# Optimization experiments

Hardware: AMD Instinct MI355X
Metric: run time of the kernel (lower is better)

The kernel has to match this reference:

```python
import jax, jax.numpy as jnp
from jax import lax

D_MODEL = 2048
BATCH = 2
SEQ = 16384
DEPTH = 4

MLA_HEADS = 6
MLA_Q_RANK = 512
MLA_KV_RANK = 256
MLA_NOPE = 128
MLA_ROPE = 64
MLA_V = 128
GLA_HEADS = 4
GLA_DK = 64
GLA_DV = 128
GLA_GATE_RANK = 16
GLA_TAU = 16.0
GLA_CHUNK = 64
DSWA_GROUPS = ((128, 1), (512, 4), (2048, 16))
DSWA_HEADS_PER_GROUP = 2
DSWA_HEADS = 6
DSWA_HEAD_DIM = 128
D_FF = 128 * ((8 * D_MODEL // 3 + 127) // 128)
ROPE_THETA = 10000.0
ALIBI_MAX_EXP = 8.0
Q_BLOCK = 128
NORM_EPS = 1e-6
NEG_INF = -1e30
IN_SPLITS = (MLA_Q_RANK, MLA_KV_RANK, MLA_ROPE,
             GLA_HEADS * GLA_DK, GLA_HEADS * GLA_DK, GLA_HEADS * GLA_DV, GLA_GATE_RANK, GLA_HEADS * GLA_DV,
             DSWA_HEADS * DSWA_HEAD_DIM, DSWA_HEADS * DSWA_HEAD_DIM, DSWA_HEADS * DSWA_HEAD_DIM,
             D_MODEL, D_MODEL, D_MODEL)
D_IN = sum(IN_SPLITS)


def rms_norm(x, g):
    xf = x.astype(jnp.float32)
    y = xf * lax.rsqrt(jnp.mean(xf * xf, axis=-1, keepdims=True) + NORM_EPS)
    return (y * g.astype(jnp.float32)).astype(x.dtype)


def swiglu(h, w_gate, w_up, w_down):
    return (jax.nn.silu(h @ w_gate) * (h @ w_up)) @ w_down


def split_columns(u):
    idx, acc = [], 0
    for s in IN_SPLITS[:-1]:
        acc += s
        idx.append(acc)
    return jnp.split(u, idx, axis=-1)


def apply_rope(x, positions):
    half = x.shape[-1] // 2
    inv_freq = ROPE_THETA ** (-jnp.arange(half, dtype=jnp.float32) / half)
    ang = positions.astype(jnp.float32)[..., None] * inv_freq
    cos = jnp.cos(ang)[:, :, None, :]
    sin = jnp.sin(ang)[:, :, None, :]
    xf = x.astype(jnp.float32)
    x1, x2 = xf[..., :half], xf[..., half:]
    return jnp.concatenate([x1 * cos - x2 * sin, x1 * sin + x2 * cos], axis=-1).astype(x.dtype)


def causal_dense_attention(q, k, v, scale):
    B, S, H, Dk = q.shape
    Dv = v.shape[-1]
    nb = S // Q_BLOCK
    qb = q.reshape(B, nb, Q_BLOCK, H, Dk).transpose(1, 0, 3, 2, 4)
    kt = k.transpose(0, 2, 1, 3)
    vt = v.transpose(0, 2, 1, 3)
    key_pos = jnp.arange(S)

    def one_block(args):
        i, q_blk = args
        s = jnp.einsum('bhqd,bhkd->bhqk', q_blk, kt, preferred_element_type=jnp.float32) * scale
        q_pos = i * Q_BLOCK + jnp.arange(Q_BLOCK)
        s = jnp.where(key_pos[None, :] <= q_pos[:, None], s, NEG_INF)
        p = jax.nn.softmax(s, axis=-1)
        return jnp.einsum('bhqk,bhkd->bhqd', p.astype(v.dtype), vt)

    out = lax.map(one_block, (jnp.arange(nb), qb))
    return out.transpose(1, 0, 3, 2, 4).reshape(B, S, H, Dv)


def mla_attention(c_q, c_kv, k_rope, positions, g_cq, g_ckv, w_uq, w_ukv, g_q, g_k):
    B, S, _ = c_q.shape
    c_q = rms_norm(c_q, g_cq)
    c_kv = rms_norm(c_kv, g_ckv)
    q = (c_q @ w_uq).reshape(B, S, MLA_HEADS, MLA_NOPE + MLA_ROPE)
    kv = (c_kv @ w_ukv).reshape(B, S, MLA_HEADS, MLA_NOPE + MLA_V)
    k_nope, v = kv[..., :MLA_NOPE], kv[..., MLA_NOPE:]
    k = jnp.concatenate([k_nope, jnp.broadcast_to(k_rope[:, :, None, :], (B, S, MLA_HEADS, MLA_ROPE))], axis=-1)
    q = rms_norm(q, g_q)
    k = rms_norm(k, g_k)
    q = jnp.concatenate([q[..., :MLA_NOPE], apply_rope(q[..., MLA_NOPE:], positions)], axis=-1)
    k = jnp.concatenate([k[..., :MLA_NOPE], apply_rope(k[..., MLA_NOPE:], positions)], axis=-1)
    out = causal_dense_attention(q, k, v, (MLA_NOPE + MLA_ROPE) ** -0.5)
    return out.reshape(B, S, MLA_HEADS * MLA_V)


def gla_mixer(q, k, v, gate_lr, r, w_gate2, b_gate2, g_o):
    B, S, _ = q.shape
    H, DK, DV, C = GLA_HEADS, GLA_DK, GLA_DV, GLA_CHUNK
    n = S // C
    log_a = jax.nn.log_sigmoid((gate_lr @ w_gate2 + b_gate2).astype(jnp.float32)) / GLA_TAU

    def chunks(t, d):
        return t.astype(jnp.float32).reshape(B, n, C, H, d).transpose(1, 0, 3, 2, 4)

    qc = chunks(q, DK) * (DK ** -0.5)
    kc, vc, ac = chunks(k, DK), chunks(v, DV), chunks(log_a, DK)
    causal = jnp.tril(jnp.ones((C, C), dtype=bool))[:, :, None]

    def step(state, inp):
        qi, ki, vi, ai = inp
        b = jnp.cumsum(ai, axis=-2)
        diff = b[:, :, :, None, :] - b[:, :, None, :, :]
        decay = jnp.exp(jnp.where(causal, diff, -jnp.inf))
        attn = jnp.einsum('bhtd,bhsd,bhtsd->bhts', qi, ki, decay)
        o = attn @ vi + jnp.einsum('bhtd,bhde->bhte', qi * jnp.exp(b), state)
        b_end = b[:, :, -1:, :]
        new_state = jnp.exp(b_end[:, :, 0, :])[..., None] * state + jnp.einsum('bhsd,bhse->bhde', ki * jnp.exp(b_end - b), vi)
        return new_state, o

    state0 = jnp.zeros((B, H, DK, DV), jnp.float32)
    _, o = lax.scan(step, state0, (qc, kc, vc, ac))
    o = o.transpose(1, 0, 3, 2, 4).reshape(B, S, H, DV)
    o = rms_norm(o, g_o).reshape(B, S, H * DV)
    return (o * jax.nn.silu(r.astype(jnp.float32))).astype(v.dtype)


def dilated_group_attention(q, k, v, slopes, window, dilation):
    B, S, H, D = q.shape
    w = window // dilation
    nblk = -(-S // window)
    s_pad = nblk * window

    def to_blocks(t):
        t = jnp.pad(t, ((0, 0), (0, s_pad - S), (0, 0), (0, 0)))
        return t.reshape(B, nblk, w, dilation, H, D)

    def with_prev(t):
        prev = jnp.pad(t[:, :-1], ((0, 0), (1, 0), (0, 0), (0, 0), (0, 0), (0, 0)))
        return jnp.concatenate([prev, t], axis=2)

    qb = to_blocks(q)
    kk = with_prev(to_blocks(k))
    vv = with_prev(to_blocks(v))
    scores = jnp.einsum('bnirhd,bnjrhd->bnrhij', qb, kk, preferred_element_type=jnp.float32) * (D ** -0.5)
    i = jnp.arange(w)[:, None]
    j = jnp.arange(2 * w)[None, :]
    steps = w + i - j
    blk = jnp.arange(nblk)[:, None, None]
    valid = (steps >= 0) & (steps <= w) & ((blk > 0) | (j >= w))
    bias = -slopes.astype(jnp.float32)[:, None, None] * (steps * dilation).astype(jnp.float32)
    scores = jnp.where(valid[None, :, None, None], scores + bias[None, None, None], NEG_INF)
    lse = jax.nn.logsumexp(scores, axis=-1)
    probs = jnp.exp(scores - lse[..., None])
    out = jnp.einsum('bnrhij,bnjrhd->bnirhd', probs.astype(v.dtype), vv)
    out = out.reshape(B, s_pad, H, D)[:, :S]
    lse = lse.transpose(0, 1, 4, 2, 3).reshape(B, s_pad, H)[:, :S]
    return out, lse


def dilated_swa_mixer(q, k, v, g_q, g_k):
    B, S, _ = q.shape
    q = rms_norm(q.reshape(B, S, DSWA_HEADS, DSWA_HEAD_DIM), g_q)
    k = rms_norm(k.reshape(B, S, DSWA_HEADS, DSWA_HEAD_DIM), g_k)
    v = v.reshape(B, S, DSWA_HEADS, DSWA_HEAD_DIM)
    slopes = 2.0 ** (-ALIBI_MAX_EXP * jnp.arange(1, DSWA_HEADS + 1, dtype=jnp.float32) / DSWA_HEADS)
    outs, lses = [], []
    for gi, (window, dilation) in enumerate(DSWA_GROUPS):
        sl = slice(gi * DSWA_HEADS_PER_GROUP, (gi + 1) * DSWA_HEADS_PER_GROUP)
        o, l = dilated_group_attention(q[:, :, sl], k[:, :, sl], v[:, :, sl], slopes[sl], window, dilation)
        outs.append(o)
        lses.append(l)
    wts = jax.nn.softmax(jnp.stack(lses, axis=0), axis=0)
    y = jnp.einsum('gbsh,gbshd->bshd', wts.astype(v.dtype), jnp.stack(outs, axis=0))
    return y.reshape(B, S, DSWA_HEADS_PER_GROUP * DSWA_HEAD_DIM)


def setup_inputs(seed: int = 0) -> dict:
    key = jax.random.key(seed)
    ks = jax.random.split(key, 32)

    def w(k, fan_in, fan_out):
        return jax.random.normal(k, (DEPTH, fan_in, fan_out), jnp.float32) * (fan_in ** -0.5)

    def gain(k, n):
        return 1.0 + 0.02 * jax.random.normal(k, (DEPTH, n), jnp.float32)

    x = jax.random.normal(ks[0], (BATCH, SEQ, D_MODEL), jnp.float32)
    offsets = jax.random.randint(ks[1], (BATCH, 1), 0, 4096, dtype=jnp.int32)
    positions = (offsets + jnp.arange(SEQ, dtype=jnp.int32)[None, :]).astype(jnp.int32)
    return {
        'x': x,
        'positions': positions,
        'ffn1_norm': gain(ks[2], D_MODEL),
        'ffn1_w_gate': w(ks[3], D_MODEL, D_FF),
        'ffn1_w_up': w(ks[4], D_MODEL, D_FF),
        'ffn1_w_down': w(ks[5], D_FF, D_MODEL),
        'mix_norm': gain(ks[6], D_MODEL),
        'w_in': w(ks[7], D_MODEL, D_IN),
        'mla_cq_norm': gain(ks[8], MLA_Q_RANK),
        'mla_ckv_norm': gain(ks[9], MLA_KV_RANK),
        'mla_w_uq': w(ks[10], MLA_Q_RANK, MLA_HEADS * (MLA_NOPE + MLA_ROPE)),
        'mla_w_ukv': w(ks[11], MLA_KV_RANK, MLA_HEADS * (MLA_NOPE + MLA_V)),
        'mla_q_norm': gain(ks[12], MLA_NOPE + MLA_ROPE),
        'mla_k_norm': gain(ks[13], MLA_NOPE + MLA_ROPE),
        'gla_w_gate2': w(ks[14], GLA_GATE_RANK, GLA_HEADS * GLA_DK),
        'gla_b_gate2': 0.1 * jax.random.normal(ks[15], (DEPTH, GLA_HEADS * GLA_DK), jnp.float32),
        'gla_o_norm': gain(ks[16], GLA_DV),
        'dswa_q_norm': gain(ks[17], DSWA_HEAD_DIM),
        'dswa_k_norm': gain(ks[18], DSWA_HEAD_DIM),
        'w_branch_a': w(ks[19], MLA_HEADS * MLA_V, D_MODEL),
        'w_branch_b': w(ks[20], GLA_HEADS * GLA_DV, D_MODEL),
        'w_branch_c': w(ks[21], DSWA_HEADS_PER_GROUP * DSWA_HEAD_DIM, D_MODEL),
        'w_out': w(ks[22], D_MODEL, D_MODEL),
        'ffn2_norm': gain(ks[23], D_MODEL),
        'ffn2_w_gate': w(ks[24], D_MODEL, D_FF),
        'ffn2_w_up': w(ks[25], D_MODEL, D_FF),
        'ffn2_w_down': w(ks[26], D_FF, D_MODEL),
    }


def reference(x, positions, ffn1_norm, ffn1_w_gate, ffn1_w_up, ffn1_w_down, mix_norm, w_in,
              mla_cq_norm, mla_ckv_norm, mla_w_uq, mla_w_ukv, mla_q_norm, mla_k_norm,
              gla_w_gate2, gla_b_gate2, gla_o_norm, dswa_q_norm, dswa_k_norm,
              w_branch_a, w_branch_b, w_branch_c, w_out,
              ffn2_norm, ffn2_w_gate, ffn2_w_up, ffn2_w_down):
    for l in range(DEPTH):
        x = x + 0.5 * swiglu(rms_norm(x, ffn1_norm[l]), ffn1_w_gate[l], ffn1_w_up[l], ffn1_w_down[l])
        h = rms_norm(x, mix_norm[l])
        (c_q, c_kv, k_rope, q_b, k_b, v_b, gate_lr, r_b,
         q_c, k_c, v_c, g_a, g_b, g_c) = split_columns(h @ w_in[l])
        y_a = mla_attention(c_q, c_kv, k_rope, positions, mla_cq_norm[l], mla_ckv_norm[l],
                            mla_w_uq[l], mla_w_ukv[l], mla_q_norm[l], mla_k_norm[l])
        y_b = gla_mixer(q_b, k_b, v_b, gate_lr, r_b, gla_w_gate2[l], gla_b_gate2[l], gla_o_norm[l])
        y_c = dilated_swa_mixer(q_c, k_c, v_c, dswa_q_norm[l], dswa_k_norm[l])
        merged = (jax.nn.sigmoid(g_a) * (y_a @ w_branch_a[l])
                  + jax.nn.sigmoid(g_b) * (y_b @ w_branch_b[l])
                  + jax.nn.sigmoid(g_c) * (y_c @ w_branch_c[l]))
        x = x + merged @ w_out[l]
        x = x + 0.5 * swiglu(rms_norm(x, ffn2_norm[l]), ffn2_w_gate[l], ffn2_w_up[l], ffn2_w_down[l])
    return x
```

## Files before the change

kernel.hip:

```cpp
#include <hip/hip_runtime.h>
#include <cstdio>
#include <cstdint>

#ifndef PG8_ASM_STAGE
#define PG8_ASM_STAGE 0
#endif
#ifndef MK_SINGLE
#define MK_SINGLE 1
#endif

__device__ __forceinline__ int lane_id_v() { int x; asm volatile("v_mbcnt_lo_u32_b32 %0, -1, 0\n\tv_mbcnt_hi_u32_b32 %0, -1, %0" : "=v"(x)); return x; }
namespace pg8 {
#define PG8_LAS __attribute__((address_space(3)))
typedef unsigned short bf16_t;
typedef short bf16x8 __attribute__((ext_vector_type(8)));
typedef float f32x4 __attribute__((ext_vector_type(4)));
typedef unsigned u32x4 __attribute__((ext_vector_type(4)));
constexpr int BM = 256, BK = 64, HALF = 128, HTB = HALF * BK * 2  , STAGE_BYTES = 8 * HTB, NXCD = 8, WGM = 8;

__host__ __device__ __forceinline__ int lds_byte(int r, int c) { const int st = (r >> 4) * 2 + (c >> 5), rr = r & 15, cc = c & 31, ob = rr * 64 + cc * 2; return st * 1024 + (ob ^ (((ob >> 9) & 1) << 5)); }
__host__ __device__ __forceinline__ void stage_rc(int b, int& R, int& C) { const int st = b / 1024, sb = b % 1024, swz = sb ^ (((sb >> 9) & 1) << 5); R = (st >> 1) * 16 + swz / 64; C = (st & 1) * 32 + (swz % 64) / 2; }
__host__ __device__ __forceinline__ int perm32(int rho) { const int n = rho >> 4, i = rho & 15; return 8 * (i >> 2) + 4 * n + (i & 3); }

struct Unit { int pm, pn; };
// ... 195 lines not shown
                    ss += ((v0[0] * v0[0] + v0[1] * v0[1]) + (v0[2] * v0[2] + v0[3] * v0[3])) + ((v1[0] * v1[0] + v1[1] * v1[1]) + (v1[2] * v1[2] + v1[3] * v1[3]));
                    *(u32x4*)(xb + off) = pack8(v0, v1); }
                ss += __shfl_xor(ss, 16); ss += __shfl_xor(ss, 32);
                if (fq == 0) ssq[(size_t)row * 32 + u.pn * 4 + wc] = ss; }
            asm volatile("" ::: "memory"); }
    }
};
struct EpiWin {
    static constexpr bool PERM = true, AFTER_DRAIN = false;
    const float* ssq; bf16_t* u1; bf16_t* u2; int ld1, ld2;
    __device__ __forceinline__ void operator()(const f32x4 (&acc)[2][2][4][2], const Unit& u, int wr, int wc, int fr, int fq) const {
        const int row0 = u.pm * BM + wr * 64 + fr; const int mode = u.pn < 17 ? 0 : (u.pn < 19 ? 1 : 2);
        bf16_t* dst = mode == 2 ? u2 : u1; const int ld = mode == 2 ? ld2 : ld1; const int col0 = (mode == 2 ? (u.pn - 19) : u.pn) * BM + wc * 32 + 8 * fq;
        float rsv[2][4];
#pragma unroll
        for (int ai = 0; ai < 2; ++ai)
#pragma unroll
            for (int m = 0; m < 4; ++m) rsv[ai][m] = row_rstd(ssq, row0 + ai * HALF + m * 16, fq);
#pragma unroll
        for (int ai = 0; ai < 2; ++ai)
#pragma unroll
            for (int m = 0; m < 4; ++m) { const int row = row0 + ai * HALF + m * 16; const float rs = rsv[ai][m];
#pragma unroll
                for (int bj = 0; bj < 2; ++bj) { f32x4 v0 = acc[ai][bj][m][0] * rs, v1 = acc[ai][bj][m][1] * rs;
                    if (mode == 1) {
#pragma unroll
                        for (int j = 0; j < 4; ++j) { v0[j] = v0[j] * fsigmoid(v0[j]); v1[j] = v1[j] * fsigmoid(v1[j]); } }
                    else if (mode == 2) {
#pragma unroll
                        for (int j = 0; j < 4; ++j) { v0[j] = fsigmoid(v0[j]); v1[j] = fsigmoid(v1[j]); } }
                    *(u32x4*)(dst + (size_t)row * ld + col0 + bj * HALF) = pack8(v0, v1); } }
    }
};
struct EpiF32 {
    static constexpr bool PERM = false, AFTER_DRAIN = false;
    float* C; int ldc;
    __device__ __forceinline__ void operator()(const f32x4 (&acc)[2][2][4][2], const Unit& u, int wr, int wc, int fr, int fq) const {
        const int row0 = u.pm * BM + wr * 64 + fr, col0 = u.pn * BM + wc * 32 + 4 * fq;
#pragma unroll
        for (int ai = 0; ai < 2; ++ai)
#pragma unroll
            for (int m = 0; m < 4; ++m) { float* rowp = C + (size_t)(row0 + ai * HALF + m * 16) * ldc + col0;
#pragma unroll
                for (int bj = 0; bj < 2; ++bj)
#pragma unroll
                    for (int n = 0; n < 2; ++n) *(f32x4*)(rowp + bj * HALF + n * 16) = acc[ai][bj][m][n]; }
    }
};
template <int MODE> struct EpiMerge {
    static constexpr bool PERM = true, AFTER_DRAIN = false;
    const bf16_t* gate; int ldg; float* m32; bf16_t* mb;
    __device__ __forceinline__ void operator()(const f32x4 (&acc)[2][2][4][2], const Unit& u, int wr, int wc, int fr, int fq) const {
        const int row0 = u.pm * BM + wr * 64 + fr, col0 = u.pn * BM + wc * 32 + 8 * fq;
#pragma unroll
        for (int ai = 0; ai < 2; ++ai)
#pragma unroll
            for (int mp = 0; mp < 2; ++mp) {
                u32x4 gw[2][2]; f32x4 mv[2][2][2];
#pragma unroll
                for (int mi = 0; mi < 2; ++mi)
#pragma unroll
                    for (int bj = 0; bj < 2; ++bj) { const int row = row0 + ai * HALF + (2 * mp + mi) * 16, col = col0 + bj * HALF; const size_t off = (size_t)row * 2048 + col;
                        gw[mi][bj] = *(const u32x4*)(gate + (size_t)row * ldg + col);
                        if (MODE >= 1) { mv[mi][bj][0] = *(const f32x4*)(m32 + off); mv[mi][bj][1] = *(const f32x4*)(m32 + off + 4); } }
#pragma unroll
                for (int mi = 0; mi < 2; ++mi)
// ... 137 lines not shown
        pv_tile(o, vb0 + buf * SHM_V, pa0, pa1, pa2, pa3);
    }
    if (hi == 0) li_l[r32] = l_reg; LDS_WAIT();
    float rli[16];
#pragma unroll
    for (int r = 0; r < 16; ++r) rli[r] = __builtin_amdgcn_rcpf(li_l[(r & 3) + 8 * (r >> 2) + 4 * hi]);
    bf16_t* Ow = u.O + (size_t)(wid * 32) * u.opitch;
#pragma unroll
    for (int r = 0; r < 16; ++r) { const int orow = (r & 3) + 8 * (r >> 2) + 4 * hi;
#pragma unroll
        for (int d0 = 0; d0 < 4; ++d0) { const float v = o[d0][r] * rli[r]; const float vn = __shfl_xor(v, 1);
            if ((r32 & 1) == 0) *(unsigned*)(Ow + (size_t)orow * u.opitch + d0 * 32 + r32) = cvtpk(v, vn); } }
    if (MODE == 1) { if (hi == 0) u.lse[(size_t)(wid * 32 + r32) * u.lsepitch] = (m_reg + __log2f(l_reg)) * LN2; }
    __syncthreads();
#undef ST_LOAD
#undef ST_WRITE
}
}

constexpr size_t al256(size_t x) { return (x + 255) & ~(size_t)255; }
constexpr size_t WS_CTL = 0, CTL_BYTES = 1u << 20;
constexpr size_t WS_ROPE = WS_CTL + CTL_BYTES;
constexpr size_t WS_SSQ = WS_ROPE + al256((size_t)MTOK * 64 * 4);
constexpr size_t WS_XB = WS_SSQ + al256((size_t)MTOK * 32 * 4);
constexpr size_t WS_W = WS_XB + al256((size_t)MTOK * DM * 2);
constexpr size_t W_GU1 = 0, W_D1 = W_GU1 + (size_t)NGU * DM, W_IN = W_D1 + (size_t)DM * FF, W_UQ = W_IN + (size_t)NIN * DM, W_UKV = W_UQ + (size_t)1280 * 512,
                 W_A = W_UKV + (size_t)1536 * 256, W_B = W_A + (size_t)DM * 768, W_C = W_B + (size_t)DM * 512, W_OUT = W_C + (size_t)DM * 256, W_GU2 = W_OUT + (size_t)DM * DM,
                 W_D2 = W_GU2 + (size_t)NGU * DM, W_END = W_D2 + (size_t)DM * FF;
constexpr size_t WS_R1 = WS_W + al256(W_END * 2);
constexpr size_t WS_R2 = WS_R1 + al256((size_t)MTOK * U2W * 2);
constexpr size_t WS_QKV = WS_R2 + al256((size_t)MTOK * U1W * 2);
constexpr size_t QKV_Q = 0, QKV_K = (size_t)NB * 6 * SEQ * 192 * 2, QKV_V = 2 * QKV_K, QKV_END = QKV_V + (size_t)NB * 6 * SEQ * 128 * 2;
constexpr size_t WS_R3 = WS_QKV + al256(QKV_END);
constexpr size_t R3_QRAW = 0, R3_KVRAW = (size_t)MTOK * QRAW_LD * 4, R3_END = R3_KVRAW + (size_t)MTOK * KVRAW_LD * 4;
constexpr size_t R3_YA = 0, R3_YB = R3_YA + (size_t)MTOK * 768 * 2, R3_YC = R3_YB + (size_t)MTOK * 512 * 2, R3_DO = R3_YC + (size_t)MTOK * 256 * 2, R3_LSE = R3_DO + (size_t)MTOK * 768 * 2;
static_assert(R3_LSE + (size_t)MTOK * 6 * 4 <= R3_END, "R3 overlay");
constexpr size_t WS_GLA = WS_R3 + al256(R3_END);
constexpr size_t GLA_DS = 0, GLA_BC = (size_t)2048 * 8192 * 4, GLA_DEC = GLA_BC + (size_t)MTOK * 256 * 4, GLA_END = GLA_DEC + (size_t)2048 * 64 * 4;
constexpr size_t WS_END = WS_GLA + al256(GLA_END);
constexpr int CW_BAR = 1024;
constexpr int CW_QUEUE = 16384;

constexpr int RING_BYTES = 131072, LDSCTL_OFF = RING_BYTES, LDS_BYTES = 147456;
constexpr int NWAVES = 8, NTHR = 512;

#define XB_TMO      128
#define XB_XCNT(j)  (256  + 64 * (j))
#define XB_XSUB(j)  (1280 + 64 * (j))
#define XB_XGEN(j)  (2304 + 64 * (j))
#define XB_TOP      3328
#define XB_TOPGEN   3392
#define XCD_BAR_WORDS 3456
#define XB_SPIN_CAP (1u << 20)
__device__ __forceinline__ unsigned xb_ld(unsigned* p)              { return __hip_atomic_load(p, __ATOMIC_RELAXED, __HIP_MEMORY_SCOPE_AGENT); }
__device__ __forceinline__ unsigned xb_add(unsigned* p, unsigned v) { return __hip_atomic_fetch_add(p, v, __ATOMIC_RELAXED, __HIP_MEMORY_SCOPE_AGENT); }
__device__ __forceinline__ unsigned xb_xcc_id() { return (unsigned)__builtin_amdgcn_s_getreg((3 << 11) | 20) & 0xFu; }
#define XB_SPIN(cond, bar) do { unsigned _sp = 0; while (cond) { __builtin_amdgcn_s_sleep(1); \
    if ((++_sp & 255u) == 0u) { if (xb_ld(&(bar)[XB_TMO])) break; if (_sp > XB_SPIN_CAP) { atomicAdd(&(bar)[XB_TMO], 1u); break; } } } } while (0)
struct XcdBarrier { unsigned* bar; unsigned x; volatile LAS unsigned* st; int wv; };
__device__ __forceinline__ bool xb_thread0(int wv) { return wv == 0 && lane_id_v() == 0; }
__device__ __forceinline__ XcdBarrier xcd_barrier_post(unsigned* bar, volatile LAS unsigned* st, int wv) {
    XcdBarrier b; b.bar = bar; b.x = xb_xcc_id(); b.st = st; b.wv = wv;
    if (xb_thread0(wv)) (void)xb_add(&bar[XB_XCNT(b.x)], 1u);
    return b;
}
__device__ __forceinline__ void xcd_barrier_complete(unsigned* bar, unsigned x, unsigned& nloc, unsigned& nx) {
    const unsigned G = gridDim.x * gridDim.y * gridDim.z;
    unsigned sum, cnt, mine, sp = 0u;
    for (;;) {
// ... 87 lines not shown
    LAS float* scr = (LAS float*)(lds + wave * 16384);
    bf16_t* W = (bf16_t*)(a.ws + WS_W);
    const size_t oFF = (size_t)l * DM * FF;
    for (int it = gw; it < WI_TOTAL; it += NGW) {
        int r = it; WMat w;
        if (r < WI_GU) { w = WMat{a.in(I_F1G) + oFF, a.in(I_F1U) + oFF, a.in(I_F1N) + (size_t)l * DM, W + W_GU1, DM, FF, NGU, 1}; }
        else if ((r -= WI_GU) < WI_GU) { w = WMat{a.in(I_F2G) + oFF, a.in(I_F2U) + oFF, a.in(I_F2N) + (size_t)l * DM, W + W_GU2, DM, FF, NGU, 1}; }
        else if ((r -= WI_GU) < WI_IN) { w = WMat{a.in(I_WIN) + (size_t)l * DM * 10832, nullptr, a.in(I_MIXN) + (size_t)l * DM, W + W_IN, DM, 10832, NIN, 2}; }
        else if ((r -= WI_IN) < WI_D) { w = WMat{a.in(I_F1D) + oFF, nullptr, nullptr, W + W_D1, FF, DM, DM, 0}; }
        else if ((r -= WI_D) < WI_D) { w = WMat{a.in(I_F2D) + oFF, nullptr, nullptr, W + W_D2, FF, DM, DM, 0}; }
        else if ((r -= WI_D) < WI_OUT) { w = WMat{a.in(I_WOUT) + (size_t)l * DM * DM, nullptr, nullptr, W + W_OUT, DM, DM, DM, 0}; }
        else if ((r -= WI_OUT) < WI_A) { w = WMat{a.in(I_WA) + (size_t)l * 768 * DM, nullptr, nullptr, W + W_A, 768, DM, DM, 0}; }
        else if ((r -= WI_A) < WI_B) { w = WMat{a.in(I_WB) + (size_t)l * 512 * DM, nullptr, nullptr, W + W_B, 512, DM, DM, 0}; }
        else if ((r -= WI_B) < WI_C) { w = WMat{a.in(I_WC) + (size_t)l * 256 * DM, nullptr, nullptr, W + W_C, 256, DM, DM, 0}; }
        else if ((r -= WI_C) < WI_UQ) { w = WMat{a.in(I_WUQ) + (size_t)l * 512 * 1152, nullptr, a.in(I_CQN) + (size_t)l * 512, W + W_UQ, 512, 1152, 1280, 0}; }
        else { r -= WI_UQ; w = WMat{a.in(I_WUKV) + (size_t)l * 256 * 1536, nullptr, a.in(I_CKVN) + (size_t)l * 256, W + W_UKV, 256, 1536, 1536, 0}; }
        wconv_item(w, r, scr, lane);
    }
}

__device__ __forceinline__ void phase_prologue(const Ctx& a, int gw, int NGW, int lane) {
    const int* pos = (const int*)a.in(I_POS);
    float* ropec = (float*)(a.ws + WS_ROPE); float* ropes = ropec + (size_t)MTOK * 32;
    const int i = lane & 31; const float invf = exp2f(-(float)i * 0.41524101186092029f);
    for (int p = gw; p < MTOK / 2; p += NGW) { const int tok = 2 * p + (lane >> 5); const float ang = (float)pos[tok] * invf; float sn, cs; sincosf(ang, &sn, &cs);
        ropec[(size_t)tok * 32 + i] = cs; ropes[(size_t)tok * 32 + i] = sn; }
    const float* x = a.in(I_X); bf16_t* xb = (bf16_t*)(a.ws + WS_XB); float* ssq = (float*)(a.ws + WS_SSQ);
    for (int m = gw; m < MTOK; m += NGW) { const f32x4* xr = (const f32x4*)(x + (size_t)m * DM) + lane; u32x2* o8 = (u32x2*)(xb + (size_t)m * DM) + lane; float s = 0.f;
#pragma unroll
        for (int j = 0; j < 8; ++j) { const f32x4 v = xr[64 * j]; s += (v[0] * v[0] + v[1] * v[1]) + (v[2] * v[2] + v[3] * v[3]); u32x2 w; w.x = pk2(v[0], v[1]); w.y = pk2(v[2], v[3]); o8[64 * j] = w; }
        s += __shfl_xor(s, 1); if ((lane & 1) == 0) ssq[(size_t)m * 32 + (lane >> 1)] = s; }
}

__device__ __forceinline__ void phase_prep(const Ctx& a, int l, int gw, int NGW, int lane, bool do_dswa) {
    bf16_t* u1 = (bf16_t*)(a.ws + WS_R2);
    const float* qraw = (const float*)(a.ws + WS_R3 + R3_QRAW); const float* kvraw = (const float*)(a.ws + WS_R3 + R3_KVRAW);
    const float* ropec = (const float*)(a.ws + WS_ROPE); const float* ropes = ropec + (size_t)MTOK * 32;
    bf16_t* Qo = (bf16_t*)(a.ws + WS_QKV + QKV_Q); bf16_t* Ko = (bf16_t*)(a.ws + WS_QKV + QKV_K); bf16_t* Vo = (bf16_t*)(a.ws + WS_QKV + QKV_V);
    const float* gq = a.in(I_QN) + (size_t)l * 192; const float* gk = a.in(I_KN) + (size_t)l * 192;
    const float gq0 = gq[lane], gq1 = gq[64 + lane], gq2 = gq[128 + lane], gk0 = gk[lane], gk1 = gk[64 + lane], gk2 = gk[128 + lane];
    const float* dq = a.in(I_DQN) + (size_t)l * 128; const float* dk = a.in(I_DKN) + (size_t)l * 128;
    const float dq0 = dq[2 * lane], dq1 = dq[2 * lane + 1], dk0 = dk[2 * lane], dk1 = dk[2 * lane + 1];
    for (int row = gw; row < MTOK; row += NGW) {
        bf16_t* ur = u1 + (size_t)row * U1W; const int b = row / SEQ, s = row % SEQ;
        float rstd_cq, rstd_ckv;
        { const bf16x8 v = *(const bf16x8*)(ur + C_CQ + lane * 8); float q = 0.f;
#pragma unroll
          for (int j = 0; j < 8; ++j) { const float f = bf2f((bf16_t)v[j]); q += f * f; }
          rstd_cq = rsqrtf(wave_sum(q) * (1.f / 512.f) + EPS); }
        { const s16x4 v = *(const s16x4*)(ur + C_CKV + lane * 4); float q = 0.f;
#pragma unroll
          for (int j = 0; j < 4; ++j) { const float f = bf2f((bf16_t)v[j]); q += f * f; }
          rstd_ckv = rsqrtf(wave_sum(q) * (1.f / 256.f) + EPS); }
        const float kr = bf2f(ur[C_KROPE + lane]); const float ssq_kr = wave_sum(kr * kr);
        const float cs = ropec[(size_t)row * 32 + (lane & 31)], sn = ropes[(size_t)row * 32 + (lane & 31)];
#pragma unroll 2
        for (int h = 0; h < 6; ++h) {
            const float* qp = qraw + (size_t)row * QRAW_LD + h * 192;
            float x0 = qp[lane] * rstd_cq, x1 = qp[64 + lane] * rstd_cq, x2 = qp[128 + lane] * rstd_cq;
            const float rq = rsqrtf(wave_sum(x0 * x0 + x1 * x1 + x2 * x2) * (1.f / 192.f) + EPS);
            x0 *= rq * gq0; x1 *= rq * gq1; x2 *= rq * gq2;
            const float xp = __shfl_xor(x2, 32); const float xr = lane < 32 ? x2 * cs - xp * sn : xp * sn + x2 * cs;
            bf16_t* qo = Qo + ((size_t)((b * 6 + h) * SEQ + s)) * 192;
            qo[lane] = (bf16_t)f2bf(x0 * QS_MLA); qo[64 + lane] = (bf16_t)f2bf(x1 * QS_MLA); qo[128 + lane] = (bf16_t)f2bf(xr * QS_MLA);
            const float* kp = kvraw + (size_t)row * KVRAW_LD + h * 256;
            float k0 = kp[lane] * rstd_ckv, k1 = kp[64 + lane] * rstd_ckv; const float v0 = kp[128 + lane] * rstd_ckv, v1 = kp[192 + lane] * rstd_ckv;
            const float rk = rsqrtf((wave_sum(k0 * k0 + k1 * k1) + ssq_kr) * (1.f / 192.f) + EPS);
            k0 *= rk * gk0; k1 *= rk * gk1; const float k2 = kr * rk * gk2;
            const float kx = __shfl_xor(k2, 32); const float kro = lane < 32 ? k2 * cs - kx * sn : kx * sn + k2 * cs;
            bf16_t* ko = Ko + ((size_t)((b * 6 + h) * SEQ + s)) * 192;
            ko[lane] = (bf16_t)f2bf(k0); ko[64 + lane] = (bf16_t)f2bf(k1); ko[128 + lane] = (bf16_t)f2bf(kro);
            bf16_t* vo = Vo + ((size_t)((b * 6 + h) * SEQ + s)) * 128;
            vo[lane] = (bf16_t)f2bf(v0); vo[64 + lane] = (bf16_t)f2bf(v1);
        }
        if (do_dswa)
#pragma unroll 2
        for (int h = 0; h < 6; ++h) {
            unsigned* qp = (unsigned*)(ur + C_QC + h * 128) + lane; unsigned* kp = (unsigned*)(ur + C_KC + h * 128) + lane;
            const unsigned qw = *qp, kw = *kp;
            float q0 = __uint_as_float(qw << 16), q1 = __uint_as_float(qw & 0xffff0000u), k0 = __uint_as_float(kw << 16), k1 = __uint_as_float(kw & 0xffff0000u);
            const float rq = rsqrtf(wave_sum(q0 * q0 + q1 * q1) * (1.f / 128.f) + EPS) * QS_DSWA, rk = rsqrtf(wave_sum(k0 * k0 + k1 * k1) * (1.f / 128.f) + EPS);
            *qp = pk2(q0 * rq * dq0, q1 * rq * dq1); *kp = pk2(k0 * rk * dk0, k1 * rk * dk1);
        }
    }
}

__device__ __forceinline__ float logsigmoidf_(float z) { return fminf(z, 0.f) - log1pf(expf(-fabsf(z))); }
__device__ __forceinline__ int crow32(int r, int hi) { return (r & 3) + 8 * (r >> 2) + 4 * hi; }
__device__ __forceinline__ void gla_local(const Ctx& a, int l, LAS unsigned char* lds, int G, int bid, const int wv) {
    int tid_ = wv * 64 + lane_id_v(); asm volatile("" : "+v"(tid_));
    const int tid = tid_, wid = __builtin_amdgcn_readfirstlane(tid >> 6), lane = tid & 63, l32 = lane & 31, hi = lane >> 5;
    LAS float* kd = (LAS float*)lds; LAS float* vv = (LAS float*)(lds + 16640); LAS float* tot = (LAS float*)(lds + 16640 + 32768);
    const bf16_t* u1 = (const bf16_t*)(a.ws + WS_R2);
    float* dS = (float*)(a.ws + WS_GLA + GLA_DS); float* bcum = (float*)(a.ws + WS_GLA + GLA_BC); float* dec = (float*)(a.ws + WS_GLA + GLA_DEC);
    const float* w2 = a.in(I_WG2) + (size_t)l * 16 * 256; const float* b2 = a.in(I_BG2) + (size_t)l * 256;
    const int d = lane, tg = wid;
    for (int ci = bid; ci < 2048; ci += G) {
        const int bh = ci >> 8, c = ci & 255, b = bh >> 2, h = bh & 3, row0 = b * SEQ + 64 * c;
        float w2c[16];
#pragma unroll
        for (int j = 0; j < 16; ++j) w2c[j] = w2[j * 256 + h * 64 + d];
        const float bias = b2[h * 64 + d];
        float bcv[8]; float run = 0.f;
#pragma unroll
        for (int i = 0; i < 8; ++i) { const int t = tg * 8 + i; const bf16_t* gl = u1 + (size_t)(row0 + t) * U1W + C_GLR;
            const bf16x8 g0 = *(const bf16x8*)gl, g1 = *(const bf16x8*)(gl + 8); float z = bias;
#pragma unroll
            for (int j = 0; j < 8; ++j) { z += bf2f((bf16_t)g0[j]) * w2c[j]; z += bf2f((bf16_t)g1[j]) * w2c[8 + j]; }
            run += logsigmoidf_(z) * (1.f / 16.f); bcv[i] = run; }
        tot[tg * 64 + d] = run;
        { const int t = tid >> 3, c0 = (tid & 7) * 16; const bf16_t* vp = u1 + (size_t)(row0 + t) * U1W + C_VB + h * 128 + c0;
          const bf16x8 v0 = *(const bf16x8*)vp, v1 = *(const bf16x8*)(vp + 8);
#pragma unroll
          for (int j = 0; j < 8; ++j) { vv[t * 128 + c0 + j] = bf2f((bf16_t)v0[j]); vv[t * 128 + c0 + 8 + j] = bf2f((bf16_t)v1[j]); } }
        __syncthreads();
// ... 144 lines not shown
constexpr int NPL = 12, NPH = 1 + NPL * DEPTH;
__global__ void __launch_bounds__(NTHR, 2) hybrid_fwd(Args args) {
    extern __shared__ __attribute__((aligned(16))) unsigned char lds_raw[];
    LAS unsigned char* lds = (LAS unsigned char*)lds_raw;
    const int tid = threadIdx.x;
    const int wv = __builtin_amdgcn_readfirstlane(tid >> 6);
    const int G = gridDim.x, bid = blockIdx.x, NGW = G * NWAVES;
#define LAUNDER() int tz_ = lane_id_v(); asm volatile("" : "+v"(tz_)); const int lane = tz_, wave = wv, gw = bid * NWAVES + wave
    volatile LAS unsigned* lctl = (volatile LAS unsigned*)(lds + LDSCTL_OFF);
    for (int u = tid; u < (LDS_BYTES - LDSCTL_OFF) / 4; u += NTHR) lctl[u] = 0u;
    __syncthreads();
    const int lo = args.ph_lo, hi = args.ph_hi;
    unsigned* ctl = (unsigned*)(args.ws + WS_CTL);
    XcdBarrier bar; bar.bar = ctl + CW_BAR; bar.x = 0; bar.st = lctl + 8; bar.wv = wv;
    if (hi - lo > 1) bar = xcd_barrier_post(ctl + CW_BAR, lctl + 8, wv);
#ifndef PH_MASK
#define PH_MASK 0xFFFF
#endif
#define IN(k) (lo <= (k) && (k) < hi)
#define EN(j) ((PH_MASK >> (j)) & 1)
#define DUMMY_OUT(p) (args.qsel ? (float*)(wz + WS_R3) : (p))
#define DUMMY_XB(p) (args.qsel ? (bf16_t*)(wz + WS_QKV) : (p))
#define DUMMY_XB2(p) (args.qsel ? (bf16_t*)(wz + WS_R2) : (p))
#define DUMMY_SSQ(p) (args.qsel ? (float*)(wz + WS_GLA) : (p))
#define SEAM(k) do { if (IN(k) && IN((k) + 1)) xcd_barrier<false>(bar); } while (0)
    unsigned char* ws = args.ws;
    volatile LAS unsigned long long* ptab = (volatile LAS unsigned long long*)(lds + LDSCTL_OFF + 256);
    if (tid < 27) ptab[tid] = (unsigned long long)args.in[tid];
    __syncthreads();
    Ctx cx; cx.ws = ws; cx.ptab = ptab;
    float* xres = args.out;
#define WSP() unsigned char* wz = ws; asm volatile("" : "+s"(wz)); \
    bf16_t* W = (bf16_t*)(wz + WS_W); bf16_t* xb = (bf16_t*)(wz + WS_XB); float* ssq = (float*)(wz + WS_SSQ); bf16_t* h1 = (bf16_t*)(wz + WS_R1); bf16_t* u2 = (bf16_t*)(wz + WS_R1); \
    bf16_t* u1 = (bf16_t*)(wz + WS_R2); float* m32 = (float*)(wz + WS_R2); bf16_t* mb = (bf16_t*)(wz + WS_QKV); float* qraw = (float*)(wz + WS_R3 + R3_QRAW); float* kvraw = (float*)(wz + WS_R3 + R3_KVRAW); \
    bf16_t* ya = (bf16_t*)(wz + WS_R3 + R3_YA); bf16_t* yb = (bf16_t*)(wz + WS_R3 + R3_YB); bf16_t* yc = (bf16_t*)(wz + WS_R3 + R3_YC); \
    (void)W; (void)xb; (void)ssq; (void)h1; (void)u2; (void)u1; (void)m32; (void)mb; (void)qraw; (void)kvraw; (void)ya; (void)yb; (void)yc

    if (EN(12) && IN(0)) { LAUNDER(); phase_prologue(cx, gw, NGW, lane); phase_wconv(cx, 0, lds, gw, NGW, wave, lane); }
    if (IN(0) && IN(1)) xcd_barrier<true>(bar);
    for (int l = 0; l < DEPTH; ++l) {
        const int pb = 1 + NPL * l;
        if (EN(0) && IN(pb + 0)) { LAUNDER(); if (l > 0) phase_wconv(cx, l, lds, gw, NGW, wave, lane); }
        SEAM(pb + 0);
        if (EN(1) && IN(pb + 1)) { WSP();
            pg8::Gemm g{xb, W + W_GU1, MTOK, NGU, DM, DM}; pg8::StaticOrder S; S.init(MTOK, NGU, G, bid);
            pg8::EpiSwiGLU E{ssq, h1, FF};
            pg8::gemm_phase<pg8::EpiSwiGLU, pg8::StaticOrder, true, true>(lds, g, S, E, wv);
        }
        SEAM(pb + 1);
        if (EN(2) && IN(pb + 2)) { WSP();
            pg8::Gemm g{h1, W + W_D1, MTOK, DM, FF, FF}; pg8::StaticOrder S; S.init(MTOK, DM, G, bid);
            pg8::EpiResid E{l == 0 ? cx.in(I_X) : (const float*)xres, DUMMY_OUT(xres), DUMMY_XB(xb), DUMMY_SSQ(ssq), 0.5f};
            pg8::gemm_phase<pg8::EpiResid, pg8::StaticOrder, true, true>(lds, g, S, E, wv);
        }
        SEAM(pb + 2);
        if (EN(3) && IN(pb + 3)) { WSP();
            pg8::Gemm g{xb, W + W_IN, MTOK, NIN, DM, DM}; pg8::StaticOrder S; S.init(MTOK, NIN, G, bid);
            pg8::EpiWin E{ssq, u1, u2, U1W, U2W};
            pg8::gemm_phase<pg8::EpiWin, pg8::StaticOrder, true, true>(lds, g, S, E, wv);
        }
        SEAM(pb + 3);
        if (EN(4) && IN(pb + 4)) { WSP();
            { pg8::Gemm g{u1 + C_CQ, W + W_UQ, MTOK, 1280, 512, U1W}; pg8::StaticOrder S; S.init(MTOK, 1280, G, bid);
              pg8::EpiF32 E{qraw, QRAW_LD};
              pg8::gemm_phase<pg8::EpiF32, pg8::StaticOrder, true, true>(lds, g, S, E, wv); }
            { pg8::Gemm g{u1 + C_CKV, W + W_UKV, MTOK, 1536, 256, U1W}; pg8::StaticOrder S; S.init(MTOK, 1536, G, bid);
              pg8::EpiF32 E{kvraw, KVRAW_LD};
              pg8::gemm_phase<pg8::EpiF32, pg8::StaticOrder, true, true>(lds, g, S, E, wv); }
        }
        SEAM(pb + 4);
        if (EN(5) && IN(pb + 5)) { LAUNDER(); phase_prep(cx, l, gw, NGW, lane, args.qsel == 0); gla_local(cx, l, lds, G, bid, wv); }
        SEAM(pb + 5);
        if (EN(6) && IN(pb + 6)) { if (bid < 128 && args.qsel == 0) gla_scan(cx, bid, wv); phase_attention(cx, l, lds, lctl + 16, wv, args.qsel); }
        SEAM(pb + 6);
        if (EN(7) && IN(pb + 7)) { LAUNDER(); gla_out(cx, l, lds, G, bid, wv); dswa_combine(cx, gw, NGW, lane); }
        SEAM(pb + 7);
        if (EN(8) && IN(pb + 8)) { WSP();
            { pg8::Gemm g{ya, W + W_A, MTOK, DM, 768, 768}; pg8::StaticOrder S; S.init(MTOK, DM, G, bid);
              pg8::EpiMerge<0> E{u2, U2W, m32, mb};
              pg8::gemm_phase<pg8::EpiMerge<0>, pg8::StaticOrder, true, true>(lds, g, S, E, wv); }
            { pg8::Gemm g{yb, W + W_B, MTOK, DM, 512, 512}; pg8::StaticOrder S; S.init(MTOK, DM, G, bid);
              pg8::EpiMerge<1> E{u2 + 2048, U2W, m32, mb};
              pg8::gemm_phase<pg8::EpiMerge<1>, pg8::StaticOrder, true, true>(lds, g, S, E, wv); }
            { pg8::Gemm g{yc, W + W_C, MTOK, DM, 256, 256}; pg8::StaticOrder S; S.init(MTOK, DM, G, bid);
              pg8::EpiMerge<2> E{u2 + 4096, U2W, m32, mb};
              pg8::gemm_phase<pg8::EpiMerge<2>, pg8::StaticOrder, true, true>(lds, g, S, E, wv); }
        }
        SEAM(pb + 8);
        if (EN(9) && IN(pb + 9)) { WSP();
            pg8::Gemm g{mb, W + W_OUT, MTOK, DM, DM, DM}; pg8::StaticOrder S; S.init(MTOK, DM, G, bid);
            pg8::EpiResid E{xres, DUMMY_OUT(xres), DUMMY_XB2(xb), DUMMY_SSQ(ssq), 1.0f};
            pg8::gemm_phase<pg8::EpiResid, pg8::StaticOrder, true, true>(lds, g, S, E, wv);
        }
        SEAM(pb + 9);
        if (EN(10) && IN(pb + 10)) { WSP();
            pg8::Gemm g{xb, W + W_GU2, MTOK, NGU, DM, DM}; pg8::StaticOrder S; S.init(MTOK, NGU, G, bid);
            pg8::EpiSwiGLU E{ssq, h1, FF};
            pg8::gemm_phase<pg8::EpiSwiGLU, pg8::StaticOrder, true, true>(lds, g, S, E, wv);
        }
        SEAM(pb + 10);
        if (EN(11) && IN(pb + 11)) { WSP();
// ... 41 lines not shown
```

Measured before the change: 30.72 ms.

## Store MLA up-projection outputs as bf16 and vectorize prep with quarter-wave rows

Measured after the change: 30.09 ms. 2.0% less time.

```diff
diff --git a/kernel.hip b/kernel.hip
--- a/kernel.hip
+++ b/kernel.hip
@@ -251,6 +251,19 @@
                     *(u32x4*)(dst + (size_t)row * ld + col0 + bj * HALF) = pack8(v0, v1); } }
     }
 };
+struct EpiBf16 {
+    static constexpr bool PERM = true, AFTER_DRAIN = false;
+    bf16_t* O; int ldc;
+    __device__ __forceinline__ void operator()(const f32x4 (&acc)[2][2][4][2], const Unit& u, int wr, int wc, int fr, int fq) const {
+        const int row0 = u.pm * BM + wr * 64 + fr, col0 = u.pn * BM + wc * 32 + 8 * fq;
+#pragma unroll
+        for (int ai = 0; ai < 2; ++ai)
+#pragma unroll
+            for (int m = 0; m < 4; ++m) { bf16_t* rowp = O + (size_t)(row0 + ai * HALF + m * 16) * ldc + col0;
+#pragma unroll
+                for (int bj = 0; bj < 2; ++bj) *(u32x4*)(rowp + bj * HALF) = pack8(acc[ai][bj][m][0], acc[ai][bj][m][1]); }
+    }
+};
 struct EpiF32 {
     static constexpr bool PERM = false, AFTER_DRAIN = false;
     float* C; int ldc;
@@ -454,9 +467,9 @@
 constexpr size_t WS_QKV = WS_R2 + al256((size_t)MTOK * U1W * 2);
 constexpr size_t QKV_Q = 0, QKV_K = (size_t)NB * 6 * SEQ * 192 * 2, QKV_V = 2 * QKV_K, QKV_END = QKV_V + (size_t)NB * 6 * SEQ * 128 * 2;
 constexpr size_t WS_R3 = WS_QKV + al256(QKV_END);
-constexpr size_t R3_QRAW = 0, R3_KVRAW = (size_t)MTOK * QRAW_LD * 4, R3_END = R3_KVRAW + (size_t)MTOK * KVRAW_LD * 4;
+constexpr size_t R3_QRAW = 0, R3_KVRAW = (size_t)MTOK * QRAW_LD * 2, R3_RAW_END = R3_KVRAW + (size_t)MTOK * KVRAW_LD * 2;
 constexpr size_t R3_YA = 0, R3_YB = R3_YA + (size_t)MTOK * 768 * 2, R3_YC = R3_YB + (size_t)MTOK * 512 * 2, R3_DO = R3_YC + (size_t)MTOK * 256 * 2, R3_LSE = R3_DO + (size_t)MTOK * 768 * 2;
-static_assert(R3_LSE + (size_t)MTOK * 6 * 4 <= R3_END, "R3 overlay");
+constexpr size_t R3_END = (R3_LSE + (size_t)MTOK * 6 * 4) > R3_RAW_END ? (R3_LSE + (size_t)MTOK * 6 * 4) : R3_RAW_END;
 constexpr size_t WS_GLA = WS_R3 + al256(R3_END);
 constexpr size_t GLA_DS = 0, GLA_BC = (size_t)2048 * 8192 * 4, GLA_DEC = GLA_BC + (size_t)MTOK * 256 * 4, GLA_END = GLA_DEC + (size_t)2048 * 64 * 4;
 constexpr size_t WS_END = WS_GLA + al256(GLA_END);
@@ -610,55 +623,80 @@
         s += __shfl_xor(s, 1); if ((lane & 1) == 0) ssq[(size_t)m * 32 + (lane >> 1)] = s; }
 }
 
+template <int CTRL> __device__ __forceinline__ float dppf(float x) { return __builtin_bit_cast(float, __builtin_amdgcn_mov_dpp(__builtin_bit_cast(int, x), CTRL, 0xf, 0xf, true)); }
+__device__ __forceinline__ float row16_sum(float x) { x += dppf<0xB1>(x); x += dppf<0x4E>(x); x += dppf<0x141>(x); x += dppf<0x128>(x); return x; }
+__device__ __forceinline__ void unpk4(const u32x2 w, float (&f)[4]) { f[0] = __uint_as_float(w.x << 16); f[1] = __uint_as_float(w.x & 0xffff0000u); f[2] = __uint_as_float(w.y << 16); f[3] = __uint_as_float(w.y & 0xffff0000u); }
+__device__ __forceinline__ void unpk8(const u32x4 w, float (&f)[8]) { f[0] = __uint_as_float(w.x << 16); f[1] = __uint_as_float(w.x & 0xffff0000u); f[2] = __uint_as_float(w.y << 16); f[3] = __uint_as_float(w.y & 0xffff0000u);
+    f[4] = __uint_as_float(w.z << 16); f[5] = __uint_as_float(w.z & 0xffff0000u); f[6] = __uint_as_float(w.w << 16); f[7] = __uint_as_float(w.w & 0xffff0000u); }
+__device__ __forceinline__ float ssq8(const u32x4 w) { float f[8]; unpk8(w, f); return ((f[0] * f[0] + f[1] * f[1]) + (f[2] * f[2] + f[3] * f[3])) + ((f[4] * f[4] + f[5] * f[5]) + (f[6] * f[6] + f[7] * f[7])); }
+__device__ __forceinline__ void rope4(float (&x)[4], const f32x4 cs, const f32x4 sn, bool first) {
+#pragma unroll
+    for (int e = 0; e < 4; ++e) { const float xp = dppf<0x128>(x[e]); x[e] = first ? x[e] * cs[e] - xp * sn[e] : xp * sn[e] + x[e] * cs[e]; }
+}
 __device__ __forceinline__ void phase_prep(const Ctx& a, int l, int gw, int NGW, int lane, bool do_dswa) {
     bf16_t* u1 = (bf16_t*)(a.ws + WS_R2);
-    const float* qraw = (const float*)(a.ws + WS_R3 + R3_QRAW); const float* kvraw = (const float*)(a.ws + WS_R3 + R3_KVRAW);
+    const bf16_t* qraw = (const bf16_t*)(a.ws + WS_R3 + R3_QRAW); const bf16_t* kvraw = (const bf16_t*)(a.ws + WS_R3 + R3_KVRAW);
     const float* ropec = (const float*)(a.ws + WS_ROPE); const float* ropes = ropec + (size_t)MTOK * 32;
     bf16_t* Qo = (bf16_t*)(a.ws + WS_QKV + QKV_Q); bf16_t* Ko = (bf16_t*)(a.ws + WS_QKV + QKV_K); bf16_t* Vo = (bf16_t*)(a.ws + WS_QKV + QKV_V);
+    const int t = lane & 15, g4 = lane >> 4; const bool first = t < 8;
     const float* gq = a.in(I_QN) + (size_t)l * 192; const float* gk = a.in(I_KN) + (size_t)l * 192;
-    const float gq0 = gq[lane], gq1 = gq[64 + lane], gq2 = gq[128 + lane], gk0 = gk[lane], gk1 = gk[64 + lane], gk2 = gk[128 + lane];
+    const f32x4 gq0 = *(const f32x4*)(gq + 4 * t), gq1 = *(const f32x4*)(gq + 64 + 4 * t), gq2 = *(const f32x4*)(gq + 128 + 4 * t);
+    const f32x4 gka = *(const f32x4*)(gk + 8 * t), gkb = *(const f32x4*)(gk + 8 * t + 4), gkr = *(const f32x4*)(gk + 128 + 4 * t);
     const float* dq = a.in(I_DQN) + (size_t)l * 128; const float* dk = a.in(I_DKN) + (size_t)l * 128;
-    const float dq0 = dq[2 * lane], dq1 = dq[2 * lane + 1], dk0 = dk[2 * lane], dk1 = dk[2 * lane + 1];
-    for (int row = gw; row < MTOK; row += NGW) {
-        bf16_t* ur = u1 + (size_t)row * U1W; const int b = row / SEQ, s = row % SEQ;
-        float rstd_cq, rstd_ckv;
-        { const bf16x8 v = *(const bf16x8*)(ur + C_CQ + lane * 8); float q = 0.f;
-#pragma unroll
-          for (int j = 0; j < 8; ++j) { const float f = bf2f((bf16_t)v[j]); q += f * f; }
-          rstd_cq = rsqrtf(wave_sum(q) * (1.f / 512.f) + EPS); }
-        { const s16x4 v = *(const s16x4*)(ur + C_CKV + lane * 4); float q = 0.f;
-#pragma unroll
-          for (int j = 0; j < 4; ++j) { const float f = bf2f((bf16_t)v[j]); q += f * f; }
-          rstd_ckv = rsqrtf(wave_sum(q) * (1.f / 256.f) + EPS); }
-        const float kr = bf2f(ur[C_KROPE + lane]); const float ssq_kr = wave_sum(kr * kr);
-        const float cs = ropec[(size_t)row * 32 + (lane & 31)], sn = ropes[(size_t)row * 32 + (lane & 31)];
+    const f32x4 dqa = *(const f32x4*)(dq + 8 * t), dqb = *(const f32x4*)(dq + 8 * t + 4), dka = *(const f32x4*)(dk + 8 * t), dkb = *(const f32x4*)(dk + 8 * t + 4);
+    for (int qd = gw; qd < MTOK / 4; qd += NGW) {
+        const int row = 4 * qd + g4; bf16_t* ur = u1 + (size_t)row * U1W; const int b = row / SEQ, s = row % SEQ;
+        float q = 0.f;
+#pragma unroll
+        for (int j = 0; j < 4; ++j) q += ssq8(*(const u32x4*)(ur + C_CQ + 8 * t + 128 * j));
+        const float rstd_cq = rsqrtf(row16_sum(q) * (1.f / 512.f) + EPS);
+        q = ssq8(*(const u32x4*)(ur + C_CKV + 8 * t)) + ssq8(*(const u32x4*)(ur + C_CKV + 128 + 8 * t));
+        const float rstd_ckv = rsqrtf(row16_sum(q) * (1.f / 256.f) + EPS);
+        float kr[4]; unpk4(*(const u32x2*)(ur + C_KROPE + 4 * t), kr);
+        const float ssq_kr = row16_sum((kr[0] * kr[0] + kr[1] * kr[1]) + (kr[2] * kr[2] + kr[3] * kr[3]));
+        const f32x4 cs = *(const f32x4*)(ropec + (size_t)row * 32 + 4 * (t & 7)), sn = *(const f32x4*)(ropes + (size_t)row * 32 + 4 * (t & 7));
 #pragma unroll 2
         for (int h = 0; h < 6; ++h) {
-            const float* qp = qraw + (size_t)row * QRAW_LD + h * 192;
-            float x0 = qp[lane] * rstd_cq, x1 = qp[64 + lane] * rstd_cq, x2 = qp[128 + lane] * rstd_cq;
-            const float rq = rsqrtf(wave_sum(x0 * x0 + x1 * x1 + x2 * x2) * (1.f / 192.f) + EPS);
-            x0 *= rq * gq0; x1 *= rq * gq1; x2 *= rq * gq2;
-            const float xp = __shfl_xor(x2, 32); const float xr = lane < 32 ? x2 * cs - xp * sn : xp * sn + x2 * cs;
-            bf16_t* qo = Qo + ((size_t)((b * 6 + h) * SEQ + s)) * 192;
-            qo[lane] = (bf16_t)f2bf(x0 * QS_MLA); qo[64 + lane] = (bf16_t)f2bf(x1 * QS_MLA); qo[128 + lane] = (bf16_t)f2bf(xr * QS_MLA);
-            const float* kp = kvraw + (size_t)row * KVRAW_LD + h * 256;
-            float k0 = kp[lane] * rstd_ckv, k1 = kp[64 + lane] * rstd_ckv; const float v0 = kp[128 + lane] * rstd_ckv, v1 = kp[192 + lane] * rstd_ckv;
-            const float rk = rsqrtf((wave_sum(k0 * k0 + k1 * k1) + ssq_kr) * (1.f / 192.f) + EPS);
-            k0 *= rk * gk0; k1 *= rk * gk1; const float k2 = kr * rk * gk2;
-            const float kx = __shfl_xor(k2, 32); const float kro = lane < 32 ? k2 * cs - kx * sn : kx * sn + k2 * cs;
+            const bf16_t* qp = qraw + (size_t)row * QRAW_LD + h * 192 + 4 * t;
+            float x0[4], x1[4], x2[4]; unpk4(*(const u32x2*)qp, x0); unpk4(*(const u32x2*)(qp + 64), x1); unpk4(*(const u32x2*)(qp + 128), x2);
+            float ss = 0.f;
+#pragma unroll
+            for (int e = 0; e < 4; ++e) { x0[e] *= rstd_cq; x1[e] *= rstd_cq; x2[e] *= rstd_cq; ss += x0[e] * x0[e] + x1[e] * x1[e] + x2[e] * x2[e]; }
+            const float rq = rsqrtf(row16_sum(ss) * (1.f / 192.f) + EPS);
+#pragma unroll
+            for (int e = 0; e < 4; ++e) { x0[e] *= rq * gq0[e]; x1[e] *= rq * gq1[e]; x2[e] *= rq * gq2[e]; }
+            rope4(x2, cs, sn, first);
+            bf16_t* qo = Qo + ((size_t)((b * 6 + h) * SEQ + s)) * 192 + 4 * t;
+            { u32x2 w; w.x = pk2(x0[0] * QS_MLA, x0[1] * QS_MLA); w.y = pk2(x0[2] * QS_MLA, x0[3] * QS_MLA); *(u32x2*)qo = w;
+              w.x = pk2(x1[0] * QS_MLA, x1[1] * QS_MLA); w.y = pk2(x1[2] * QS_MLA, x1[3] * QS_MLA); *(u32x2*)(qo + 64) = w;
+              w.x = pk2(x2[0] * QS_MLA, x2[1] * QS_MLA); w.y = pk2(x2[2] * QS_MLA, x2[3] * QS_MLA); *(u32x2*)(qo + 128) = w; }
+            const bf16_t* kp = kvraw + (size_t)row * KVRAW_LD + h * 256 + 8 * t;
+            float kn[8], vv[8]; unpk8(*(const u32x4*)kp, kn); unpk8(*(const u32x4*)(kp + 128), vv);
+            ss = 0.f;
+#pragma unroll
+            for (int e = 0; e < 8; ++e) { kn[e] *= rstd_ckv; vv[e] *= rstd_ckv; ss += kn[e] * kn[e]; }
+            const float rk = rsqrtf((row16_sum(ss) + ssq_kr) * (1.f / 192.f) + EPS);
+            float kx[4];
+#pragma unroll
+            for (int e = 0; e < 4; ++e) { kn[e] *= rk * gka[e]; kn[4 + e] *= rk * gkb[e]; kx[e] = kr[e] * rk * gkr[e]; }
+            rope4(kx, cs, sn, first);
             bf16_t* ko = Ko + ((size_t)((b * 6 + h) * SEQ + s)) * 192;
-            ko[lane] = (bf16_t)f2bf(k0); ko[64 + lane] = (bf16_t)f2bf(k1); ko[128 + lane] = (bf16_t)f2bf(kro);
-            bf16_t* vo = Vo + ((size_t)((b * 6 + h) * SEQ + s)) * 128;
-            vo[lane] = (bf16_t)f2bf(v0); vo[64 + lane] = (bf16_t)f2bf(v1);
+            { u32x4 w; w.x = pk2(kn[0], kn[1]); w.y = pk2(kn[2], kn[3]); w.z = pk2(kn[4], kn[5]); w.w = pk2(kn[6], kn[7]); *(u32x4*)(ko + 8 * t) = w;
+              u32x2 w2; w2.x = pk2(kx[0], kx[1]); w2.y = pk2(kx[2], kx[3]); *(u32x2*)(ko + 128 + 4 * t) = w2;
+              w.x = pk2(vv[0], vv[1]); w.y = pk2(vv[2], vv[3]); w.z = pk2(vv[4], vv[5]); w.w = pk2(vv[6], vv[7]);
+              *(u32x4*)(Vo + ((size_t)((b * 6 + h) * SEQ + s)) * 128 + 8 * t) = w; }
         }
         if (do_dswa)
 #pragma unroll 2
         for (int h = 0; h < 6; ++h) {
-            unsigned* qp = (unsigned*)(ur + C_QC + h * 128) + lane; unsigned* kp = (unsigned*)(ur + C_KC + h * 128) + lane;
-            const unsigned qw = *qp, kw = *kp;
-            float q0 = __uint_as_float(qw << 16), q1 = __uint_as_float(qw & 0xffff0000u), k0 = __uint_as_float(kw << 16), k1 = __uint_as_float(kw & 0xffff0000u);
-            const float rq = rsqrtf(wave_sum(q0 * q0 + q1 * q1) * (1.f / 128.f) + EPS) * QS_DSWA, rk = rsqrtf(wave_sum(k0 * k0 + k1 * k1) * (1.f / 128.f) + EPS);
-            *qp = pk2(q0 * rq * dq0, q1 * rq * dq1); *kp = pk2(k0 * rk * dk0, k1 * rk * dk1);
+            u32x4* qp = (u32x4*)(ur + C_QC + h * 128 + 8 * t); u32x4* kp = (u32x4*)(ur + C_KC + h * 128 + 8 * t);
+            float qv[8], kv[8]; unpk8(*qp, qv); unpk8(*kp, kv);
+            float sq = 0.f, sk = 0.f;
+#pragma unroll
+            for (int e = 0; e < 8; ++e) { sq += qv[e] * qv[e]; sk += kv[e] * kv[e]; }
+            const float rq = rsqrtf(row16_sum(sq) * (1.f / 128.f) + EPS) * QS_DSWA, rk = rsqrtf(row16_sum(sk) * (1.f / 128.f) + EPS);
+            u32x4 w; w.x = pk2(qv[0] * rq * dqa[0], qv[1] * rq * dqa[1]); w.y = pk2(qv[2] * rq * dqa[2], qv[3] * rq * dqa[3]); w.z = pk2(qv[4] * rq * dqb[0], qv[5] * rq * dqb[1]); w.w = pk2(qv[6] * rq * dqb[2], qv[7] * rq * dqb[3]); *qp = w;
+            w.x = pk2(kv[0] * rk * dka[0], kv[1] * rk * dka[1]); w.y = pk2(kv[2] * rk * dka[2], kv[3] * rk * dka[3]); w.z = pk2(kv[4] * rk * dkb[0], kv[5] * rk * dkb[1]); w.w = pk2(kv[6] * rk * dkb[2], kv[7] * rk * dkb[3]); *kp = w;
         }
     }
 }
@@ -869,7 +907,7 @@
     float* xres = args.out;
 #define WSP() unsigned char* wz = ws; asm volatile("" : "+s"(wz)); \
     bf16_t* W = (bf16_t*)(wz + WS_W); bf16_t* xb = (bf16_t*)(wz + WS_XB); float* ssq = (float*)(wz + WS_SSQ); bf16_t* h1 = (bf16_t*)(wz + WS_R1); bf16_t* u2 = (bf16_t*)(wz + WS_R1); \
-    bf16_t* u1 = (bf16_t*)(wz + WS_R2); float* m32 = (float*)(wz + WS_R2); bf16_t* mb = (bf16_t*)(wz + WS_QKV); float* qraw = (float*)(wz + WS_R3 + R3_QRAW); float* kvraw = (float*)(wz + WS_R3 + R3_KVRAW); \
+    bf16_t* u1 = (bf16_t*)(wz + WS_R2); float* m32 = (float*)(wz + WS_R2); bf16_t* mb = (bf16_t*)(wz + WS_QKV); bf16_t* qraw = (bf16_t*)(wz + WS_R3 + R3_QRAW); bf16_t* kvraw = (bf16_t*)(wz + WS_R3 + R3_KVRAW); \
     bf16_t* ya = (bf16_t*)(wz + WS_R3 + R3_YA); bf16_t* yb = (bf16_t*)(wz + WS_R3 + R3_YB); bf16_t* yc = (bf16_t*)(wz + WS_R3 + R3_YC); \
     (void)W; (void)xb; (void)ssq; (void)h1; (void)u2; (void)u1; (void)m32; (void)mb; (void)qraw; (void)kvraw; (void)ya; (void)yb; (void)yc
 
@@ -899,11 +937,11 @@
         SEAM(pb + 3);
         if (EN(4) && IN(pb + 4)) { WSP();
             { pg8::Gemm g{u1 + C_CQ, W + W_UQ, MTOK, 1280, 512, U1W}; pg8::StaticOrder S; S.init(MTOK, 1280, G, bid);
-              pg8::EpiF32 E{qraw, QRAW_LD};
-              pg8::gemm_phase<pg8::EpiF32, pg8::StaticOrder, true, true>(lds, g, S, E, wv); }
+              pg8::EpiBf16 E{qraw, QRAW_LD};
+              pg8::gemm_phase<pg8::EpiBf16, pg8::StaticOrder, true, true>(lds, g, S, E, wv); }
             { pg8::Gemm g{u1 + C_CKV, W + W_UKV, MTOK, 1536, 256, U1W}; pg8::StaticOrder S; S.init(MTOK, 1536, G, bid);
-              pg8::EpiF32 E{kvraw, KVRAW_LD};
-              pg8::gemm_phase<pg8::EpiF32, pg8::StaticOrder, true, true>(lds, g, S, E, wv); }
+              pg8::EpiBf16 E{kvraw, KVRAW_LD};
+              pg8::gemm_phase<pg8::EpiBf16, pg8::StaticOrder, true, true>(lds, g, S, E, wv); }
         }
         SEAM(pb + 4);
         if (EN(5) && IN(pb + 5)) { LAUNDER(); phase_prep(cx, l, gw, NGW, lane, args.qsel == 0); gla_local(cx, l, lds, G, bid, wv); }
```
